# Performance work log

Measured on AMD Instinct MI355X. Metric: run time of the kernel, lower is better.

## Reference

```python
import jax, jax.numpy as jnp
from jax import lax

D_MODEL = 1024
BATCH = 4
SEQ = 8192
DEPTH = 2

HEAD_DIM = 64
N_HEADS = 16
DIL_WINDOWS = (128, 512, 2048)
DIL_RATES = (1, 4, 16)
N_DIL = 3
N_KV_HEADS = 2
CMP_STRIDE = 16
CMP_LEN = 32
CMP_HIDDEN = 128
SEL_BLOCK = 64
N_SELECT = 16
SLIDE_WINDOW = 512
D_FF = 2816
Q_BLOCK = 128
ROPE_THETA = 10000.0
EPS = 1e-6


def rms_norm(x, g):
    xf = x.astype(jnp.float32)
    y = xf * lax.rsqrt(jnp.mean(xf * xf, axis=-1, keepdims=True) + EPS)
    return (y * g.astype(jnp.float32)).astype(x.dtype)


def modulate(x, shift, scale):
    return x * (1.0 + scale) + shift


def rope(x):
    s = x.shape[1]
    half = HEAD_DIM // 2
    inv = ROPE_THETA ** (-jnp.arange(half, dtype=jnp.float32) / half)
    ang = jnp.arange(s, dtype=jnp.float32)[:, None] * inv[None, :]
    cos = jnp.cos(ang)[None, :, None, :]
    sin = jnp.sin(ang)[None, :, None, :]
    xf = x.astype(jnp.float32)
    x1, x2 = xf[..., :half], xf[..., half:]
    return jnp.concatenate([x1 * cos - x2 * sin, x1 * sin + x2 * cos], axis=-1).astype(x.dtype)


def swiglu(x, w_in, w_out):
    g, u = jnp.split(x @ w_in, 2, axis=-1)
    return (jax.nn.silu(g) * u) @ w_out


def masked_softmax(s, mask):
    s = jnp.where(mask, s, -jnp.inf)
    m = jnp.max(s, axis=-1, keepdims=True)
    m = jnp.where(jnp.isfinite(m), m, 0.0)
    p = jnp.exp(s - m)
    return p / jnp.maximum(jnp.sum(p, axis=-1, keepdims=True), 1e-30)


def _ada(mod, s):
    return mod[:, s, 0][:, None, :], mod[:, s, 1][:, None, :], 1.0 + mod[:, s, 2][:, None, :]


def banded_causal_attention(q, k, v, n_back):
    n, h, l, hd = q.shape
    nb = -(-l // Q_BLOCK)
    lp = nb * Q_BLOCK
    front = (-(-n_back // Q_BLOCK)) * Q_BLOCK
    kw = front + Q_BLOCK
    qp = jnp.pad(q, ((0, 0), (0, 0), (0, lp - l), (0, 0)))
    kp = jnp.pad(k, ((0, 0), (0, 0), (front, lp - l), (0, 0)))
    vp = jnp.pad(v, ((0, 0), (0, 0), (front, lp - l), (0, 0)))
    qi = jnp.arange(Q_BLOCK)[:, None]
    ki = jnp.arange(kw)[None, :]
    dist = front + qi - ki
    band = (dist >= 0) & (dist <= n_back)
    scale = HEAD_DIM ** -0.5

    def step(bi):
        start = bi * Q_BLOCK
        qb = lax.dynamic_slice_in_dim(qp, start, Q_BLOCK, axis=2)
        kb = lax.dynamic_slice_in_dim(kp, start, kw, axis=2)
        vb = lax.dynamic_slice_in_dim(vp, start, kw, axis=2)
        s = jnp.einsum('nhqd,nhkd->nhqk', qb, kb).astype(jnp.float32) * scale
        s = jnp.where(band & (start - front + ki >= 0), s, -jnp.inf)
        m = jnp.max(s, axis=-1, keepdims=True)
        p = jnp.exp(s - m)
        den = jnp.sum(p, axis=-1, keepdims=True)
        o = jnp.einsum('nhqk,nhkd->nhqd', (p / den).astype(vb.dtype), vb)
        return o, (m + jnp.log(den))[..., 0]

    o, lse = lax.map(step, jnp.arange(nb))
    o = jnp.moveaxis(o, 0, 2).reshape(n, h, lp, hd)[:, :, :l]
    lse = jnp.moveaxis(lse, 0, 2).reshape(n, h, lp)[:, :, :l]
    return o, lse


def dilated_attention(q, k, v, window, rate):
    b, s, h, hd = q.shape
    l = s // rate

    def to_res(t):
        return t.reshape(b, l, rate, h, hd).transpose(0, 2, 3, 1, 4).reshape(b * rate, h, l, hd)

    o, lse = banded_causal_attention(to_res(q), to_res(k), to_res(v), window // rate)
    o = o.reshape(b, rate, h, l, hd).transpose(0, 3, 1, 2, 4).reshape(b, s, h, hd)
    lse = lse.reshape(b, rate, h, l).transpose(0, 3, 1, 2).reshape(b, s, h)
    return o, lse


def dilated_mixer(u, w_qkv, q_gain, k_gain, w_o):
    b, s, _ = u.shape
    qkv = (u @ w_qkv).reshape(b, s, N_DIL, 3, N_HEADS, HEAD_DIM)
    outs, lses = [], []
    for g in range(N_DIL):
        q = rope(rms_norm(qkv[:, :, g, 0], q_gain[g]))
        k = rope(rms_norm(qkv[:, :, g, 1], k_gain[g]))
        o, lse = dilated_attention(q, k, qkv[:, :, g, 2], DIL_WINDOWS[g], DIL_RATES[g])
        outs.append(o.astype(jnp.float32))
        lses.append(lse)
    w = jax.nn.softmax(jnp.stack(lses, axis=0), axis=0)
    o = jnp.sum(w[..., None] * jnp.stack(outs, axis=0), axis=0).astype(u.dtype)
    return o.reshape(b, s, N_HEADS * HEAD_DIM) @ w_o


def shared_kv(h, shift, scale, kv_norm_g, w_kv, kv_k_gain, cmp_pos, phi_w1, phi_w2):
    b, s, _ = h.shape
    u = modulate(rms_norm(h, kv_norm_g), shift, scale)
    kv = (u @ w_kv).reshape(b, s, 3, 2, N_KV_HEADS, HEAD_DIM)
    nsb = s // CMP_STRIDE
    nper = CMP_LEN // CMP_STRIDE
    n_c = nsb - nper + 1

    def compress(t, i):
        tb = t.reshape(b, nsb, CMP_STRIDE, N_KV_HEADS, HEAD_DIM)
        blocks = jnp.concatenate([tb[:, j:j + n_c] for j in range(nper)], axis=2)
        blocks = blocks + cmp_pos[i][None, None, :, None, :]
        flat = blocks.transpose(0, 1, 3, 2, 4).reshape(b, n_c, N_KV_HEADS, CMP_LEN * HEAD_DIM)
        return jax.nn.silu(flat @ phi_w1[i]) @ phi_w2[i]

    k_cmp = rms_norm(compress(kv[:, :, 0, 0], 0), kv_k_gain[0]).transpose(0, 2, 1, 3)
    v_cmp = compress(kv[:, :, 0, 1], 1).transpose(0, 2, 1, 3)
    n_s = s // SEL_BLOCK

    def to_blocks(t):
        return t.reshape(b, n_s, SEL_BLOCK, N_KV_HEADS, HEAD_DIM).transpose(0, 3, 1, 2, 4)

    k_slc = to_blocks(rope(rms_norm(kv[:, :, 1, 0], kv_k_gain[1])))
    v_slc = to_blocks(kv[:, :, 1, 1])
    pad = ((0, 0), (0, 0), (SLIDE_WINDOW, 0), (0, 0))
    k_win = jnp.pad(rope(rms_norm(kv[:, :, 2, 0], kv_k_gain[2])).transpose(0, 2, 1, 3), pad)
    v_win = jnp.pad(kv[:, :, 2, 1].transpose(0, 2, 1, 3), pad)
    return k_cmp, v_cmp, k_slc, v_slc, k_win, v_win


def block_importance(p, n_s):
    r = SEL_BLOCK // CMP_STRIDE
    nper = CMP_LEN // CMP_STRIDE
    left = nper - 1
    n_c = p.shape[-1]
    right = r * n_s + r - n_c
    pp = jnp.pad(p, [(0, 0)] * (p.ndim - 1) + [(left, right)])
    imp = None
    for o in range(-left, r):
        w = sum(1 for m in range(r) for n in range(nper) if m - n == o)
        sl = pp[..., o + left:o + left + r * n_s:r]
        imp = w * sl if imp is None else imp + w * sl
    return imp


def nsa_mixer(u, k_cmp, v_cmp, k_slc, v_slc, k_win, v_win, w_qg, q_gain, w_o):
    b, s, _ = u.shape
    grp = N_HEADS // N_KV_HEADS
    hdim = N_HEADS * HEAD_DIM
    qg = u @ w_qg
    q = rms_norm(qg[..., :hdim].reshape(b, s, N_HEADS, HEAD_DIM), q_gain)
    gates = jax.nn.sigmoid(qg[..., hdim:].astype(jnp.float32))
    gates = gates.reshape(b, s, 3, N_KV_HEADS, grp).transpose(2, 0, 3, 4, 1)

    def to_grp(t):
        return t.reshape(b, s, N_KV_HEADS, grp, HEAD_DIM).transpose(0, 2, 3, 1, 4)

    q_nope = to_grp(q)
    q_rope = to_grp(rope(q))
    n_c = k_cmp.shape[2]
    n_s = k_slc.shape[2]
    topk = min(N_SELECT, n_s)
    cmp_end = jnp.arange(n_c) * CMP_STRIDE + CMP_LEN - 1
    blk = jnp.arange(n_s)
    qi = jnp.arange(Q_BLOCK)
    ki = jnp.arange(SLIDE_WINDOW + Q_BLOCK)[None, :]
    wdist = SLIDE_WINDOW + qi[:, None] - ki
    wband = (wdist >= 0) & (wdist < SLIDE_WINDOW)
    bi_idx = jnp.arange(b)[:, None, None, None]
    hi_idx = jnp.arange(N_KV_HEADS)[None, :, None, None]
    scale = HEAD_DIM ** -0.5

    def step(bi):
        start = bi * Q_BLOCK
        t = start + qi
        qn = lax.dynamic_slice_in_dim(q_nope, start, Q_BLOCK, axis=3)
        qr = lax.dynamic_slice_in_dim(q_rope, start, Q_BLOCK, axis=3)
        gb = lax.dynamic_slice_in_dim(gates, start, Q_BLOCK, axis=4)
        sc = jnp.einsum('bkgqd,bkcd->bkgqc', qn, k_cmp).astype(jnp.float32) * scale
        p_cmp = masked_softmax(sc, cmp_end[None, :] <= t[:, None])
        o_cmp = jnp.einsum('bkgqc,bkcd->bkgqd', p_cmp.astype(v_cmp.dtype), v_cmp)
        imp = block_importance(jnp.sum(p_cmp, axis=2), n_s)
        jt = (t // SEL_BLOCK)[:, None]
        forced = (blk == 0) | (blk == jt) | (blk == jt - 1)
        imp = jnp.where(blk > jt, -jnp.inf, jnp.where(forced, jnp.inf, imp))
        _, idx = lax.top_k(imp, topk)
        ks = k_slc[bi_idx, hi_idx, idx].reshape(b, N_KV_HEADS, Q_BLOCK, topk * SEL_BLOCK, HEAD_DIM)
        vs = v_slc[bi_idx, hi_idx, idx].reshape(b, N_KV_HEADS, Q_BLOCK, topk * SEL_BLOCK, HEAD_DIM)
        kpos = (idx[..., None] * SEL_BLOCK + jnp.arange(SEL_BLOCK)).reshape(b, N_KV_HEADS, Q_BLOCK, topk * SEL_BLOCK)
        ss = jnp.einsum('bkgqd,bkqnd->bkgqn', qr, ks).astype(jnp.float32) * scale
        p_s = masked_softmax(ss, (kpos <= t[:, None])[:, :, None])
        o_slc = jnp.einsum('bkgqn,bkqnd->bkgqd', p_s.astype(vs.dtype), vs)
        kw = lax.dynamic_slice_in_dim(k_win, start, SLIDE_WINDOW + Q_BLOCK, axis=2)
        vw = lax.dynamic_slice_in_dim(v_win, start, SLIDE_WINDOW + Q_BLOCK, axis=2)
        sw = jnp.einsum('bkgqd,bknd->bkgqn', qr, kw).astype(jnp.float32) * scale
        p_w = masked_softmax(sw, wband & (start - SLIDE_WINDOW + ki >= 0))
        o_win = jnp.einsum('bkgqn,bknd->bkgqd', p_w.astype(vw.dtype), vw)
        o = gb[0][..., None] * o_cmp + gb[1][..., None] * o_slc + gb[2][..., None] * o_win
        return o.astype(u.dtype)

    o = lax.map(step, jnp.arange(s // Q_BLOCK))
    o = o.transpose(1, 0, 4, 2, 3, 5).reshape(b, s, hdim)
    return o @ w_o


def setup_inputs(seed: int = 0) -> dict:
    key = jax.random.key(seed)
    ks = jax.random.split(key, 22)
    n_a = DEPTH // 2
    n_b = DEPTH - n_a
    d = D_MODEL
    hdim = N_HEADS * HEAD_DIM

    def nrm(k, shape, fan_in, gain=1.0):
        return jax.random.normal(k, shape, jnp.float32) * (gain * fan_in ** -0.5)

    def gain_init(k, shape):
        return 1.0 + 0.02 * jax.random.normal(k, shape, jnp.float32)

    return {
        'x': jax.random.normal(ks[0], (BATCH, SEQ, d), jnp.float32),
        'c': jax.random.normal(ks[1], (BATCH, d), jnp.float32),
        'norm_g': gain_init(ks[2], (DEPTH, 3, d)),
        'w_ada': nrm(ks[3], (DEPTH, d, 9 * d), d, 0.1),
        'b_ada': 0.01 * jax.random.normal(ks[4], (DEPTH, 9 * d), jnp.float32),
        'ffn_w_in': nrm(ks[5], (DEPTH, 2, d, 2 * D_FF), d),
        'ffn_w_out': nrm(ks[6], (DEPTH, 2, D_FF, d), D_FF),
        'a_w_qkv': nrm(ks[7], (n_a, d, N_DIL * 3 * hdim), d),
        'a_q_gain': gain_init(ks[8], (n_a, N_DIL, HEAD_DIM)),
        'a_k_gain': gain_init(ks[9], (n_a, N_DIL, HEAD_DIM)),
        'a_w_o': nrm(ks[10], (n_a, hdim, d), hdim),
        'kv_norm_g': gain_init(ks[11], (d,)),
        'w_ada_kv': nrm(ks[12], (d, 2 * d), d, 0.1),
        'b_ada_kv': 0.01 * jax.random.normal(ks[13], (2 * d,), jnp.float32),
        'w_kv': nrm(ks[14], (d, 3 * 2 * N_KV_HEADS * HEAD_DIM), d),
        'kv_k_gain': gain_init(ks[15], (3, HEAD_DIM)),
        'cmp_pos': 0.1 * jax.random.normal(ks[16], (2, CMP_LEN, HEAD_DIM), jnp.float32),
# ... rest of the reference not shown
```

## Files before the change

### kernel.hip

```cpp
#include <hip/hip_runtime.h>
#include <hip/hip_cooperative_groups.h>
#include <cstdio>
#include <cstring>
namespace cg = cooperative_groups;

#define DI __device__ __forceinline__
#define LAS __attribute__((address_space(3)))
typedef unsigned short bf16_t;
typedef short bf16x8 __attribute__((ext_vector_type(8)));
typedef short s16x4 __attribute__((ext_vector_type(4)));
typedef float f32x2 __attribute__((ext_vector_type(2)));
typedef float f32x4 __attribute__((ext_vector_type(4)));
typedef float f32x16 __attribute__((ext_vector_type(16)));
typedef unsigned u32x2 __attribute__((ext_vector_type(2)));
typedef unsigned u32x4 __attribute__((ext_vector_type(4)));
typedef __bf16 bf16x2_t __attribute__((ext_vector_type(2)));

constexpr int NB = 4, SEQ = 8192, DM = 1024, NTOK = NB * SEQ, DFF = 2816;
constexpr int MODW = 20480;
constexpr float EPSN = 1e-6f;
constexpr float SC2 = 0.125f * 1.44269504088896f;
constexpr float LN2 = 0.69314718055994531f;
constexpr int LDS_BYTES = 163840;
constexpr int BV_FFN = 4 * 5632, BV_QKV = 4 * BV_FFN, BV_KV = BV_QKV + 4 * 9216, BV_QG = BV_KV + 4 * 768;

constexpr size_t MiB = 1ull << 20;
constexpr size_t WS_WIN = 0;
constexpr size_t WS_WOUT = 44 * MiB;
constexpr size_t WS_WQKV = 66 * MiB;
constexpr size_t WS_WOA = 84 * MiB;
constexpr size_t WS_WKV = 86 * MiB;
constexpr size_t WS_WQG = 88 * MiB;
constexpr size_t WS_WOB = 91 * MiB;
constexpr size_t WS_WPHI1 = 93 * MiB;
constexpr size_t WS_WPHI2 = 95 * MiB;
constexpr size_t WS_MODP = 96 * MiB;
constexpr size_t WS_SSPA = 96 * MiB;
constexpr size_t WS_SSPB = 98 * MiB;
constexpr size_t WS_BV = 100 * MiB;
constexpr size_t WS_GS = 100 * MiB + 768 * 1024;
constexpr size_t WS_MODF = 101 * MiB;
constexpr size_t WS_ROPEC = 102 * MiB;
constexpr size_t WS_ROPES = 103 * MiB;
constexpr size_t WS_BIAS1 = 104 * MiB;
constexpr size_t WS_LSE = 105 * MiB;
constexpr size_t WS_GATES = 106 * MiB;
constexpr size_t WS_H16 = 112 * MiB;
constexpr size_t WS_BIG = 176 * MiB;
constexpr size_t WS_HID = WS_BIG;
constexpr size_t WS_QKVG = WS_BIG;
constexpr size_t WS_OACC = 368 * MiB;
constexpr size_t WS_UKV = 352 * MiB;
constexpr size_t WS_KV = 416 * MiB;
constexpr size_t WS_HC = 466 * MiB;
constexpr size_t WS_CMP = 470 * MiB;
constexpr size_t WS_QN = WS_BIG;
// ... 486 lines not shown
#pragma unroll
                for (int j = 0; j < 4; ++j) y[j] = v[i][j] * (g[j] * (1.0f + sc[j]));
                *(u32x2*)(out + (size_t)row * DM + col) = (u32x2){pk2(y[0], y[1]), pk2(y[2], y[3])}; }
            if (lane == 0) ssp[row] = ss;
        }
    }
}
DI void phase_normmod(const float* h, const float* g1, const float* mod1, bf16_t* out1, const float* g2, const float* mod2, bf16_t* out2, const int tid, const int bid, const int nblk) {
    const int lane = tid & 63, wid = tid >> 6;
    for (int row = bid * 8 + wid; row < NTOK; row += nblk * 8) {
        const int b = row >> 13; const f32x4* hr = (const f32x4*)(h + (size_t)row * DM);
        f32x4 v[4]; float ss = 0.f;
#pragma unroll
        for (int i = 0; i < 4; ++i) { v[i] = hr[lane + 64 * i]; ss += v[i][0] * v[i][0] + v[i][1] * v[i][1] + v[i][2] * v[i][2] + v[i][3] * v[i][3]; }
        ss = wave_sum(ss);
        const float rinv = rsqrtf(ss * (1.0f / DM) + EPSN);
#pragma unroll
        for (int i = 0; i < 4; ++i) { const int col = 4 * (lane + 64 * i);
            { const f32x4 g = *(const f32x4*)(g1 + col), sh = *(const f32x4*)(mod1 + (size_t)b * MODW + col), sc = *(const f32x4*)(mod1 + (size_t)b * MODW + 1024 + col);
              float y[4];
#pragma unroll
              for (int j = 0; j < 4; ++j) y[j] = v[i][j] * rinv * g[j] * (1.0f + sc[j]) + sh[j];
              *(u32x2*)(out1 + (size_t)row * DM + col) = (u32x2){pk2(y[0], y[1]), pk2(y[2], y[3])}; }
            if (out2) { const f32x4 g = *(const f32x4*)(g2 + col), sh = *(const f32x4*)(mod2 + (size_t)b * MODW + col), sc = *(const f32x4*)(mod2 + (size_t)b * MODW + 1024 + col);
              float y[4];
#pragma unroll
              for (int j = 0; j < 4; ++j) y[j] = v[i][j] * rinv * g[j] * (1.0f + sc[j]) + sh[j];
              *(u32x2*)(out2 + (size_t)row * DM + col) = (u32x2){pk2(y[0], y[1]), pk2(y[2], y[3])}; }
        }
    }
}

constexpr int ROWB = 144;
constexpr int ROWBV = 192;
#define MFMA32(a, b, c) __builtin_amdgcn_mfma_f32_32x32x16_bf16((a), (b), (c), 0, 0, 0)
DI f32x16 qk_tile(const LAS unsigned char* Kt, const bf16x8 (&Qb)[4], int r, int h) {
    f32x16 st;
#pragma unroll
    for (int i = 0; i < 16; ++i) st[i] = 0.f;
#pragma unroll
    for (int ks = 0; ks < 4; ++ks) { const bf16x8 kf = *(const LAS bf16x8*)(Kt + r * ROWB + (16 * ks + 8 * h) * 2); st = MFMA32(kf, Qb[ks], st); }
    return st;
}
template <int RB = 144>
DI void pv_tile(const LAS unsigned char* Vt, const float (&pv)[16], f32x16 (&o)[2], int lane) {
    const int h = lane >> 5, dg = (lane >> 4) & 1, i16 = lane & 15;
    const LAS unsigned char* vb = Vt + (4 * h + (i16 >> 2)) * RB + (16 * dg + 4 * (i16 & 3)) * 2;
#pragma unroll
    for (int s = 0; s < 2; ++s) {
        u32x4 pw; pw.x = pk2(pv[8 * s], pv[8 * s + 1]); pw.y = pk2(pv[8 * s + 2], pv[8 * s + 3]); pw.z = pk2(pv[8 * s + 4], pv[8 * s + 5]); pw.w = pk2(pv[8 * s + 6], pv[8 * s + 7]);
        const bf16x8 pf = __builtin_bit_cast(bf16x8, pw);
#pragma unroll
        for (int mt = 0; mt < 2; ++mt) {
            const s16x4 lo = __builtin_amdgcn_ds_read_tr16_b64_v4i16((LAS s16x4*)(vb + (16 * s) * RB + mt * 64));
            const s16x4 hi = __builtin_amdgcn_ds_read_tr16_b64_v4i16((LAS s16x4*)(vb + (16 * s + 8) * RB + mt * 64));
            const bf16x8 vf = __builtin_shufflevector(lo, hi, 0, 1, 2, 3, 4, 5, 6, 7);
            o[mt] = MFMA32(vf, pf, o[mt]);
        }
    }
}
template <bool MASKED>
DI void softmax_fx(const f32x16& st, unsigned vmask, float bias, float& lsum, float (&pv)[16]) {
    float ps = 0.f;
#pragma unroll
    for (int i = 0; i < 16; ++i) { float s = fmaf(st[i], SC2, bias); if (MASKED) s = ((vmask >> i) & 1u) ? s : -1e30f; const float pe = __builtin_amdgcn_exp2f(s); pv[i] = pe; ps += pe; }
    lsum += ps;
}
DI float softmax_shift(const float* gq, const float* gk, int lane) {
    float a = fabsf(gq[lane]), b = fabsf(gk[lane]);
    for (int o = 32; o >= 1; o >>= 1) { a = fmaxf(a, __shfl_xor(a, o, 64)); b = fmaxf(b, __shfl_xor(b, o, 64)); }
    return fmaxf(0.f, 64.0f * SC2 * a * b - 60.0f);
}

DI void qk_pair(const LAS unsigned char* Kt, const bf16x8 (&Qb)[4], int r, int h, f32x16& s0, f32x16& s1) {
#pragma unroll
    for (int i = 0; i < 16; ++i) { s0[i] = 0.f; s1[i] = 0.f; }
#pragma unroll
    for (int ks = 0; ks < 4; ++ks) { const bf16x8 k0 = *(const LAS bf16x8*)(Kt + r * ROWB + (16 * ks + 8 * h) * 2), k1 = *(const LAS bf16x8*)(Kt + (32 + r) * ROWB + (16 * ks + 8 * h) * 2);
        s0 = MFMA32(k0, Qb[ks], s0); s1 = MFMA32(k1, Qb[ks], s1); }
}
DI void pv_pair(const LAS unsigned char* Vt, const float (&p0)[16], const float (&p1)[16], f32x16 (&o)[2], int lane) {
    pv_tile<ROWBV>(Vt, p0, o, lane); pv_tile<ROWBV>(Vt + 32 * ROWBV, p1, o, lane);
}
DI void phase_dilated(KP p, LAS unsigned char* lds, int g, const int tid, const int bid, const int nblk) {
    const int R = g == 0 ? 1 : (g == 1 ? 4 : 16), nqb = (SEQ / R) / 256, nunits = NB * R * 16 * nqb;
    const bf16_t* qkv = (const bf16_t*)(p->ws + WS_QKVG); bf16_t* oacc = (bf16_t*)(p->ws + WS_OACC); float* lse = (float*)(p->ws + WS_LSE);
    const int lane = tid & 63, wid = tid >> 6, r = lane & 31, h = lane >> 5;
    LAS unsigned char* Ks = lds; LAS unsigned char* Vs = lds + 384 * ROWB; LAS unsigned char* Qs = lds + 768 * ROWB;
    const float shift = softmax_shift(p->a_q_gain + g * 64, p->a_k_gain + g * 64, lane);
    u32x4 rg[16];
    auto load_unit = [&](int un) {
        const int qb_ = un % nqb; int tmp_ = un / nqb; const int hd_ = tmp_ % 16; tmp_ /= 16; const int res_ = tmp_ % R, b_ = tmp_ / R;
        const int Q0_ = qb_ * 256, kbase_ = Q0_ - 128;
#pragma unroll
        for (int j = 0; j < 16; ++j) { const int idx = tid + 512 * j;
            const int row = idx >> 3, ch = idx & 7; const int which = row < 384 ? 0 : (row < 768 ? 1 : 2);
            const int lr = row - (which == 0 ? 0 : (which == 1 ? 384 : 768));
            const int mm = which < 2 ? kbase_ + lr : Q0_ + lr;
            u32x4 val = {0u, 0u, 0u, 0u};
            if (mm >= 0) { const size_t tok = (size_t)b_ * SEQ + (size_t)mm * R + res_; const int col = (which == 0 ? 1024 : (which == 1 ? 2048 : 0)) + hd_ * 64 + ch * 8;
                val = *(const u32x4*)(qkv + tok * 3072 + col); }
            rg[j] = val; }
    };
    const bool swz = ((nblk & 7) == 0) && (nunits % nblk == 0);
    const int nit = (nunits + nblk - 1) / nblk;
    auto unit_of = [&](int i) { return swz ? (bid & 7) * (nunits >> 3) + i * (nblk >> 3) + (bid >> 3) : i * nblk + bid; };
    if (unit_of(0) < nunits) load_unit(unit_of(0));
    for (int it = 0; it < nit; ++it) {
        const int unit = unit_of(it); if (unit >= nunits) break;
        const int qb = unit % nqb; int tmp = unit / nqb; const int hd = tmp % 16; tmp /= 16; const int res = tmp % R, b = tmp / R;
        const int Q0 = qb * 256, kbase = Q0 - 128;
#pragma unroll
        for (int j = 0; j < 16; ++j) { const int idx = tid + 512 * j; *(LAS u32x4*)(lds + (idx >> 3) * ROWB + (idx & 7) * 16) = rg[j]; }
        __syncthreads();
        if (it + 1 < nit && unit_of(it + 1) < nunits) load_unit(unit_of(it + 1));
// ... 5 lines not shown
        for (int i = 0; i < 16; ++i) { o[0][i] = 0.f; o[1][i] = 0.f; }
        const int qm = Q0 + 32 * wid + r;
        for (int tt = 0; tt < 5; ++tt) {
            const int jt = wid + tt; const int k0 = kbase + 32 * jt;
            if (k0 + 31 < 0) continue;
            const f32x16 st = qk_tile(Ks + jt * 32 * ROWB, Qb, r, h);
            float pv[16];
            if (tt == 0 || tt == 4) {
                unsigned vmask = 0u;
#pragma unroll
                for (int i = 0; i < 16; ++i) { const int km = k0 + crow(i, h); const bool ok = (km <= qm) && (qm - km <= 128); vmask |= ok ? (1u << i) : 0u; }
                softmax_fx<true>(st, vmask, -shift, lsum, pv);
            } else softmax_fx<false>(st, 0u, -shift, lsum, pv);
            pv_tile(Vs + jt * 32 * ROWB, pv, o, lane);
        }
        const float ltot = lsum + __shfl_xor(lsum, 32, 64);
        const float inv = 1.0f / ltot; const float lse_cur = (shift + log2f(ltot)) * LN2;
        const size_t tok = (size_t)b * SEQ + (size_t)qm * R + res;
        float wp = 0.f, wc2 = 1.f, lse_new = lse_cur;
        if (g > 0) { const float lp = lse[tok * 16 + hd]; const float mxl = fmaxf(lp, lse_cur); lse_new = mxl + logf(__expf(lp - mxl) + __expf(lse_cur - mxl)); wp = __expf(lp - lse_new); wc2 = __expf(lse_cur - lse_new); }
        bf16_t* op = oacc + tok * DM + hd * 64;
#pragma unroll
        for (int mt = 0; mt < 2; ++mt)
#pragma unroll
            for (int ig = 0; ig < 4; ++ig) { const int d0 = 32 * mt + 8 * ig + 4 * h;
                float v0 = o[mt][4 * ig] * inv * wc2, v1 = o[mt][4 * ig + 1] * inv * wc2, v2 = o[mt][4 * ig + 2] * inv * wc2, v3 = o[mt][4 * ig + 3] * inv * wc2;
                if (g > 0) { const u32x2 pr = *(const u32x2*)(op + d0); v0 += wp * bf_lo(pr.x); v1 += wp * bf_hi(pr.x); v2 += wp * bf_lo(pr.y); v3 += wp * bf_hi(pr.y); }
                *(u32x2*)(op + d0) = (u32x2){pk2(v0, v1), pk2(v2, v3)}; }
        if (h == 0) lse[tok * 16 + hd] = lse_new;
        __syncthreads();
    }
}

constexpr int NSA_KVBUF = 128 * ROWB + 128 * ROWBV;
constexpr int NSA_PSUM = 2 * NSA_KVBUF;
constexpr int NSA_IMP = NSA_PSUM + 8 * 4 * 512 * 4;
constexpr int NSA_SEL = NSA_IMP + 8 * 128 * 4;
template <int CH, bool WHOLE = false, class F>
DI void stream_keys(const int tid, const bf16_t* Kg, const bf16_t* Vg, int key_lo, int nch, LAS unsigned char* lds, F&& fn) {
    static_assert(CH == 128, "ring image is laid out for 128-key chunks");
    constexpr int BUF = NSA_KVBUF, KBLK = 128 * 9 / 64, NBLK = KBLK + 128 * 12 / 64, NIT = (NBLK + 7) / 8;
    const int wid = __builtin_amdgcn_readfirstlane(tid >> 6), lane = tid & 63;
    auto issue = [&](int c, LAS unsigned char* buf) {
#pragma unroll
        for (int i = 0; i < NIT; ++i) { const int blk = i * 8 + wid;
            if (blk < NBLK) { const int L = blk * 64 + lane; const bool isv = blk >= KBLK; const int Lr = L - (isv ? 128 * 9 : 0); const int ppr = isv ? 12 : 9; const int row = Lr / ppr, ch = Lr - row * ppr;
                const bf16_t* srcp = (isv ? Vg : Kg) + (size_t)(key_lo + c * CH + row) * 64 + (ch >= 8 ? 0 : ch) * 8;
                __builtin_amdgcn_global_load_lds((const unsigned*)srcp, (LAS unsigned*)(buf + blk * 1024), 16, 0, 0); } }
    };
    issue(0, lds);
    for (int c = 0; c < nch; ++c) {
        LAS unsigned char* buf = lds + (c & 1) * BUF;
        asm volatile("s_waitcnt vmcnt(0)" ::: "memory");
        __syncthreads();
        if (c + 1 < nch) issue(c + 1, lds + ((c + 1) & 1) * BUF);
        if (WHOLE) fn(key_lo + c * CH, buf, buf + CH * ROWB);
        else {
#pragma unroll 1
        for (int t2 = 0; t2 < CH / 64; ++t2) fn(key_lo + c * CH + t2 * 64, buf + t2 * 64 * ROWB, buf + CH * ROWB + t2 * 64 * ROWBV); }
    }
    __syncthreads();
}
DI void load_q(bf16x8 (&Qb)[4], const bf16_t* q, size_t tok, int head, int h) {
#pragma unroll
    for (int ks = 0; ks < 4; ++ks) Qb[ks] = *(const bf16x8*)(q + tok * DM + head * 64 + 16 * ks + 8 * h);
}
DI void phase_nsa(KP p, LAS unsigned char* lds, const int tid, const int bid, const int nblk) {
    const bf16_t* kvb = (const bf16_t*)(p->ws + WS_KV); const bf16_t* cmpb = (const bf16_t*)(p->ws + WS_CMP);
    const bf16_t* qn = (const bf16_t*)(p->ws + WS_QN); const bf16_t* qr = (const bf16_t*)(p->ws + WS_QR);
    const float* gates = (const float*)(p->ws + WS_GATES); bf16_t* outp = (bf16_t*)(p->ws + WS_UKV);
    const int lane = tid & 63, wid = tid >> 6, r = lane & 31, h = lane >> 5, ql = r >> 3, hl = r & 7;
    LAS float* psw = (LAS float*)(lds + NSA_PSUM + wid * 4 * 512 * 4);
    LAS float* impw = (LAS float*)(lds + NSA_IMP + wid * 128 * 4);
    LAS unsigned long long* selw = (LAS unsigned long long*)(lds + NSA_SEL + wid * 64);
    const int nunits = NB * 2 * (SEQ / 32);
    const float shc = __int_as_float(__builtin_amdgcn_readfirstlane(__float_as_int(softmax_shift(p->b_q_gain, p->kv_k_gain, lane))));
    const float shs = __int_as_float(__builtin_amdgcn_readfirstlane(__float_as_int(softmax_shift(p->b_q_gain, p->kv_k_gain + 64, lane))));
    const float shw = __int_as_float(__builtin_amdgcn_readfirstlane(__float_as_int(softmax_shift(p->b_q_gain, p->kv_k_gain + 128, lane))));
    for (int it = 0; it * nblk < nunits; ++it) {
        const int bi = (it & 1) ? (nblk - 1 - bid) : bid;
        const int unit = it * nblk + bi;
        if (unit >= nunits) continue;
        const int qb = unit >> 3, b = (unit >> 1) & 3, kvh = unit & 1;
        const int t0 = qb * 32, tw = t0 + 4 * wid, t = tw + ql;
        const size_t tok = (size_t)b * SEQ + t; const int head = kvh * 8 + hl;
        bf16x8 Qb[4];
        {
            load_q(Qb, qn, tok, head, h);
            const bf16_t* Kc = cmpb + (size_t)(b * 2 + kvh) * 512 * 64; const bf16_t* Vc = cmpb + (size_t)4096 * 64 + (size_t)(b * 2 + kvh) * 512 * 64;
            const int ncv = t0 / 16 + 1 > 511 ? 511 : t0 / 16 + 1; const int nch = (ncv + 127) / 128;
            for (int i = lane; i < 4 * 512; i += 64) psw[i] = 0.f;
            float lsum = 0.f;
// ... 52 lines not shown
            const int rank0 = (int)__popcll(beq0 & ltm), rank1 = (int)__popcll(beq0) + (int)__popcll(beq1 & ltm);
            const bool sel0 = fsel[0] || (cand[0] && key[0] > prefix) || (eq0 && rank0 < remaining), sel1 = fsel[1] || (cand[1] && key[1] > prefix) || (eq1 && rank1 < remaining);
            const unsigned long long blo = __ballot(sel0), bhi = __ballot(sel1);
            if (ql == q4) { sello = blo; selhi = bhi; }
        }
        (void)impw;
        (void)selw;
        { LAS float* stash = (LAS float*)(lds + wid * 8192);
#pragma unroll
          for (int i = 0; i < 32; ++i) psw[i * 64 + lane] = stash[i * 64 + lane]; }
        __syncthreads();
        load_q(Qb, qr, tok, head, h);
        {
            const bf16_t* Kg = kvb + (size_t)((((1 * 2 + 0) * 4 + b) * 2 + kvh)) * SEQ * 64; const bf16_t* Vg = kvb + (size_t)((((1 * 2 + 1) * 4 + b) * 2 + kvh)) * SEQ * 64;
            const int nch = (t0 + 32 + 127) / 128;
            float lsum = 0.f; f32x16 o[2];
#pragma unroll
            for (int i = 0; i < 16; ++i) { o[0][i] = 0.f; o[1][i] = 0.f; }
            stream_keys<128, true>(tid, Kg, Vg, 0, nch, lds, [&](int k0, const LAS unsigned char* Kt, const LAS unsigned char* Vt) {
                if (k0 > tw + 3) return;
                const int bj = k0 >> 6;
                const bool selx = ((bj < 64 ? (sello >> bj) : (selhi >> (bj - 64))) & 1ull) != 0ull, sely = ((bj < 64 ? (sello >> (bj + 1)) : (selhi >> (bj - 63))) & 1ull) != 0ull;
                const bool anyx = __ballot(selx) != 0ull, anyy = (k0 + 64 <= tw + 3) && (__ballot(sely) != 0ull);
                if (anyx && anyy) {
                    f32x16 s0, s1, s2, s3; qk_pair(Kt, Qb, r, h, s0, s1); qk_pair(Kt + 64 * ROWB, Qb, r, h, s2, s3);
                    float p0[16], p1[16], p2[16], p3[16];
                    const float bx = selx ? -shs : -1e30f, by = sely ? -shs : -1e30f;
                    if (k0 + 127 > tw) {
                        unsigned vm0 = 0u, vm1 = 0u, vm2 = 0u, vm3 = 0u;
#pragma unroll
                        for (int i = 0; i < 16; ++i) { const int kp = k0 + crow(i, h); vm0 |= (kp <= t) ? (1u << i) : 0u; vm1 |= (kp + 32 <= t) ? (1u << i) : 0u; vm2 |= (kp + 64 <= t) ? (1u << i) : 0u; vm3 |= (kp + 96 <= t) ? (1u << i) : 0u; }
                        softmax_fx<true>(s0, vm0, bx, lsum, p0); softmax_fx<true>(s1, vm1, bx, lsum, p1); softmax_fx<true>(s2, vm2, by, lsum, p2); softmax_fx<true>(s3, vm3, by, lsum, p3);
                    } else { softmax_fx<false>(s0, 0u, bx, lsum, p0); softmax_fx<false>(s1, 0u, bx, lsum, p1); softmax_fx<false>(s2, 0u, by, lsum, p2); softmax_fx<false>(s3, 0u, by, lsum, p3); }
                    pv_pair(Vt, p0, p1, o, lane); pv_pair(Vt + 64 * ROWBV, p2, p3, o, lane);
                } else if (anyx || anyy) {
                    const int off = anyx ? 0 : 64; const int kk = k0 + off; const bool sel = anyx ? selx : sely;
                    f32x16 s0, s1; qk_pair(Kt + off * ROWB, Qb, r, h, s0, s1);
                    float p0[16], p1[16];
                    const float bias = sel ? -shs : -1e30f;
                    if (kk + 63 > tw) {
                        unsigned vm0 = 0u, vm1 = 0u;
#pragma unroll
                        for (int i = 0; i < 16; ++i) { const int kp = kk + crow(i, h); vm0 |= (kp <= t) ? (1u << i) : 0u; vm1 |= (kp + 32 <= t) ? (1u << i) : 0u; }
                        softmax_fx<true>(s0, vm0, bias, lsum, p0); softmax_fx<true>(s1, vm1, bias, lsum, p1);
                    } else { softmax_fx<false>(s0, 0u, bias, lsum, p0); softmax_fx<false>(s1, 0u, bias, lsum, p1); }
                    pv_pair(Vt + off * ROWBV, p0, p1, o, lane);
                }
            });
            const float ltot = lsum + __shfl_xor(lsum, 32, 64);
            const float sc = gates[tok * 48 + 16 + head] / fmaxf(ltot, 1e-30f);
#pragma unroll
            for (int i = 0; i < 16; ++i) { psw[i * 64 + lane] += sc * o[0][i]; psw[(16 + i) * 64 + lane] += sc * o[1][i]; }
        }
        {
            const bf16_t* Kg = kvb + (size_t)((((2 * 2 + 0) * 4 + b) * 2 + kvh)) * SEQ * 64; const bf16_t* Vg = kvb + (size_t)((((2 * 2 + 1) * 4 + b) * 2 + kvh)) * SEQ * 64;
            const int lo = t0 - 511 < 0 ? 0 : ((t0 - 511) & ~127); const int nch = (t0 + 32 - lo + 127) / 128;
            float lsum = 0.f; f32x16 o[2];
#pragma unroll
            for (int i = 0; i < 16; ++i) { o[0][i] = 0.f; o[1][i] = 0.f; }
            stream_keys<128>(tid, Kg, Vg, lo, nch, lds, [&](int k0, const LAS unsigned char* Kt, const LAS unsigned char* Vt) {
                if (k0 > tw + 3 || k0 + 63 < tw - 511) return;
                f32x16 s0, s1; qk_pair(Kt, Qb, r, h, s0, s1);
                float p0[16], p1[16];
                if (k0 + 63 > tw || k0 < tw + 3 - 511) {
                    unsigned vm0 = 0u, vm1 = 0u;
#pragma unroll
                    for (int i = 0; i < 16; ++i) { const int kp = k0 + crow(i, h); vm0 |= (kp <= t && t - kp < 512) ? (1u << i) : 0u; vm1 |= (kp + 32 <= t && t - kp - 32 < 512) ? (1u << i) : 0u; }
                    softmax_fx<true>(s0, vm0, -shw, lsum, p0); softmax_fx<true>(s1, vm1, -shw, lsum, p1);
                } else { softmax_fx<false>(s0, 0u, -shw, lsum, p0); softmax_fx<false>(s1, 0u, -shw, lsum, p1); }
                pv_pair(Vt, p0, p1, o, lane);
            });
            const float ltot = lsum + __shfl_xor(lsum, 32, 64);
            const float sc = gates[tok * 48 + 32 + head] / fmaxf(ltot, 1e-30f);
            bf16_t* op = outp + tok * DM + head * 64;
#pragma unroll
            for (int mt = 0; mt < 2; ++mt)
#pragma unroll
                for (int ig = 0; ig < 4; ++ig) { const int d0 = 32 * mt + 8 * ig + 4 * h; float w[4];
#pragma unroll
// ... 51 lines not shown
            asm volatile("s_waitcnt vmcnt(0)" ::: "memory");
            const unsigned og = xb_add(&bar[XB_TOP], 1u);
            const unsigned tg = og / nx;
            if (og + 1u == (tg + 1u) * nx) xb_add(&bar[XB_TOPGEN], 1u);
            else XB_SPIN(xb_ld(&bar[XB_TOPGEN]) == tg, bar);
            __builtin_amdgcn_fence(__ATOMIC_ACQUIRE, "agent");
            xb_add(&bar[XB_XGEN(b.x)], 1u);
            asm volatile("s_waitcnt vmcnt(0)" ::: "memory");
        } else {
            XB_SPIN(xb_ld(&bar[XB_XGEN(b.x)]) == gen, bar);
            __builtin_amdgcn_fence(__ATOMIC_ACQUIRE, "agent");
            asm volatile("s_waitcnt vmcnt(0)" ::: "memory");
        }
    }
    __syncthreads();
}

DI const float* modp(KP p, int l, int sub, int which) { return (const float*)(p->ws + WS_MODF) + l * 9216 + sub * 3072 + which * 1024; }
template <class Epi>
DI void run_gemm(const int tid, LAS unsigned char* lds, const bf16_t* A, int lda, const bf16_t* Bt, int ldb, int M, int N, int K, const Epi& E, int G, int c) {
    int Kv = K; asm volatile("" : "+s"(Kv));
    pg8::Gemm g; g.A = A; g.Bt = Bt; g.M = M; g.N = N; g.K = Kv; g.lda = lda; g.ldb = ldb;
    if (lda == 64) { g.kstepA = 256 * 64 * 2; g.hstepA = 128 * 64 * 2; g.tstepA = (size_t)(K / 64) * (256 * 64 * 2); }
    else { g.kstepA = 128; g.hstepA = (size_t)128 * lda * 2; g.tstepA = (size_t)256 * lda * 2; }
    pg8::StaticOrder S; S.init(M, N, G, c);
    pg8::gemm_phase<Epi>(lds, g, S, E, tid);
}
constexpr int NPHASE = 21;
__global__ void __launch_bounds__(512, 2) mega(const Params p_unused) {
    KP p0 = (KP)__builtin_amdgcn_kernarg_segment_ptr();
    extern __shared__ __attribute__((aligned(16))) unsigned char shm[];
    LAS unsigned char* lds = (LAS unsigned char*)shm;
    cg::grid_group grid = cg::this_grid();
    volatile LAS unsigned* xst = (volatile LAS unsigned*)(lds + 163824);
    if (threadIdx.x == 0) { xst[0] = 0u; xst[1] = 0u; xst[2] = 0u; xst[3] = 0u; }
    __syncthreads();
    const XcdBarrier xb = xcd_barrier_post((unsigned*)(p0->ws + WS_BAR), xst);
    const int ph_hi = p0->ph_hi;
    const int wid_s = __builtin_amdgcn_readfirstlane((int)threadIdx.x >> 6);
    { int tid0 = threadIdx.x, bc0 = blockIdx.x, G0 = gridDim.x; asm volatile("" : "+v"(tid0)); asm volatile("" : "+s"(bc0)); asm volatile("" : "+s"(G0)); phase_prep(p0, lds, tid0, bc0, G0); }
    grid.sync();
    for (int phi = 1; phi < ph_hi; ++phi) {
        int ph = phi;
#ifdef PROBE_PH
        if (phi > PROBE_PH) ph = phi - 1;
#endif
        KP p = p0; asm volatile("" : "+s"(p));
        unsigned char* ws = p->ws;
        const float* cosT = (const float*)(ws + WS_ROPEC); const float* sinT = (const float*)(ws + WS_ROPES);
        bf16_t* U = (bf16_t*)(p->out); bf16_t* HID = (bf16_t*)(ws + WS_HID); unsigned short* H16 = (unsigned short*)(ws + WS_H16);
        float* ssq = (float*)(ws + WS_SSPA); const float* bv = (const float*)(ws + WS_BV); const float* gsv = (const float*)(ws + WS_GS);
        unsigned zz = 0u; asm volatile("" : "+v"(zz));
        int tid = (wid_s << 6) | (int)__builtin_amdgcn_mbcnt_hi(~0u, __builtin_amdgcn_mbcnt_lo(~0u, zz)), bc = blockIdx.x, G = gridDim.x;
        asm volatile("" : "+v"(tid)); asm volatile("" : "+s"(bc)); asm volatile("" : "+s"(G));
        if (phi > 1) xcd_barrier(xb, tid);
        switch (ph) {
        case 1: phase_modfinal(p, tid, bc, G); break;
        case 2: phase_bias(p, lds, tid, bc, G); break;
        case 3: { EpiSwiGLU e{HID, ssq + 0 * NTOK, bv + 0 * BV_FFN}; run_gemm(tid, lds, U, DM, (const bf16_t*)(ws + WS_WIN) + (size_t)0 * 5632 * DM, DM, NTOK, 5632, DM, e, G, bc); } break;
        case 4: { EpiResidN<false, true> e{p->x, H16, modp(p, 0, 0, 2), 0.5f, ssq + 1 * NTOK, U, gsv + 1 * 4096, U, gsv + 1 * 4096}; run_gemm(tid, lds, HID, 64, (const bf16_t*)(ws + WS_WOUT) + (size_t)0 * DM * DFF, DFF, NTOK, DM, DFF, e, G, bc); } break;
        case 5: case 7: case 9: { const int g = (ph - 5) >> 1;
            EpiQKV e{(bf16_t*)(ws + WS_QKVG), p->a_q_gain + g * 64, p->a_k_gain + g * 64, cosT, sinT, ssq + 1 * NTOK, bv + BV_QKV, g * 3072};
            run_gemm(tid, lds, U, DM, (const bf16_t*)(ws + WS_WQKV) + (size_t)g * 3072 * DM, DM, NTOK, 3072, DM, e, G, bc); } break;
        case 6: case 8: case 10: phase_dilated(p, lds, (ph - 6) >> 1, tid, bc, G); break;
        case 11: { EpiResidN<false, false> e{H16, H16, modp(p, 0, 1, 2), 1.0f, ssq + 2 * NTOK, U, gsv + 2 * 4096, U, gsv + 2 * 4096}; run_gemm(tid, lds, (const bf16_t*)(ws + WS_OACC), DM, (const bf16_t*)(ws + WS_WOA), DM, NTOK, DM, DM, e, G, bc); } break;
        case 12: { EpiSwiGLU e{HID, ssq + 2 * NTOK, bv + 1 * BV_FFN}; run_gemm(tid, lds, U, DM, (const bf16_t*)(ws + WS_WIN) + (size_t)1 * 5632 * DM, DM, NTOK, 5632, DM, e, G, bc); } break;
        case 13: { EpiResidN<true, false> e{H16, H16, modp(p, 0, 2, 2), 0.5f, ssq + 3 * NTOK, U, gsv + 3 * 4096, (bf16_t*)(ws + WS_UKV), gsv + 4 * 4096}; run_gemm(tid, lds, HID, 64, (const bf16_t*)(ws + WS_WOUT) + (size_t)1 * DM * DFF, DFF, NTOK, DM, DFF, e, G, bc); } break;
        case 14: { EpiKV ek{(bf16_t*)(ws + WS_KV), p->kv_k_gain, cosT, sinT, ssq + 3 * NTOK, bv + BV_KV}; run_gemm(tid, lds, (const bf16_t*)(ws + WS_UKV), DM, (const bf16_t*)(ws + WS_WKV), DM, NTOK, 768, DM, ek, G, bc);
                   EpiSwiGLU e{HID, ssq + 3 * NTOK, bv + 2 * BV_FFN}; run_gemm(tid, lds, U, DM, (const bf16_t*)(ws + WS_WIN) + (size_t)2 * 5632 * DM, DM, NTOK, 5632, DM, e, G, bc); } break;
        case 15: { if (bc < 32) { const int which = bc >> 4; EpiCmp1 ec{(bf16_t*)(ws + WS_HC) + (size_t)which * 4096 * 256, (const float*)(ws + WS_BIAS1) + which * 128};
                       run_gemm(tid, lds, (const bf16_t*)(ws + WS_KV) + (size_t)which * 4096 * 1024, 1024, (const bf16_t*)(ws + WS_WPHI1) + (size_t)which * 256 * 2048, 2048, 4096, 256, 2048, ec, 16, bc & 15); }
                   EpiResidN<false, false> e{H16, H16, modp(p, 1, 0, 2), 0.5f, ssq + 5 * NTOK, U, gsv + 5 * 4096, U, gsv + 5 * 4096}; run_gemm(tid, lds, HID, 64, (const bf16_t*)(ws + WS_WOUT) + (size_t)2 * DM * DFF, DFF, NTOK, DM, DFF, e, G, bc); } break;
        case 16: { if (bc < 16) { EpiCmp2<true> ec{(bf16_t*)(ws + WS_CMP), p->kv_k_gain};
                       run_gemm(tid, lds, (const bf16_t*)(ws + WS_HC), 256, (const bf16_t*)(ws + WS_WPHI2), 256, 4096, 256, 256, ec, 16, bc & 15); }
                   else if (bc < 32) { EpiCmp2<false> ec{(bf16_t*)(ws + WS_CMP) + (size_t)4096 * 64, p->kv_k_gain};
                       run_gemm(tid, lds, (const bf16_t*)(ws + WS_HC) + (size_t)4096 * 256, 256, (const bf16_t*)(ws + WS_WPHI2) + (size_t)256 * 256, 256, 4096, 256, 256, ec, 16, bc & 15); }
                   EpiQG e{(bf16_t*)(ws + WS_QN), (bf16_t*)(ws + WS_QR), (float*)(ws + WS_GATES), p->b_q_gain, cosT, sinT, ssq + 5 * NTOK, bv + BV_QG};
                   run_gemm(tid, lds, U, DM, (const bf16_t*)(ws + WS_WQG), DM, NTOK, 1280, DM, e, G, bc); } break;
        case 17: phase_nsa(p, lds, tid, bc, G); break;
        case 18: { EpiResidN<false, false> e{H16, H16, modp(p, 1, 1, 2), 1.0f, ssq + 6 * NTOK, U, gsv + 6 * 4096, U, gsv + 6 * 4096}; run_gemm(tid, lds, (const bf16_t*)(ws + WS_UKV), DM, (const bf16_t*)(ws + WS_WOB), DM, NTOK, DM, DM, e, G, bc); } break;
        case 19: { EpiSwiGLU e{HID, ssq + 3 * NTOK + 3 * NTOK, bv + 3 * BV_FFN}; run_gemm(tid, lds, U, DM, (const bf16_t*)(ws + WS_WIN) + (size_t)3 * 5632 * DM, DM, NTOK, 5632, DM, e, G, bc); } break;
        case 20: { EpiResid e{H16, p->out, modp(p, 1, 2, 2), 0.5f}; run_gemm(tid, lds, HID, 64, (const bf16_t*)(ws + WS_WOUT) + (size_t)3 * DM * DFF, DFF, NTOK, DM, DFF, e, G, bc); } break;
        default: break;
        }
    }
}

static void set_job(Job& j, const float* src, bf16_t* dst, int nsrc, int ksrc, int kdst, int ndst, int perm) { j.src = src; j.dst = dst; j.nsrc = nsrc; j.ksrc = ksrc; j.kdst = kdst; j.ndst = ndst; j.perm = perm; j.pad = 0; }
extern "C" void kernel_launch(void* const* d_in, const int* in_sizes, int n_in, void* d_out, int out_size, void* d_ws, size_t ws_size, hipStream_t stream) {
    static int grid_blocks = 0;
    if (grid_blocks == 0) {
        if (n_in != 22 || ws_size < WS_NEED) { fprintf(stderr, "kernel_launch: unexpected inputs (%d) or workspace (%zu)\n", n_in, ws_size); grid_blocks = -1; return; }
        int dev = 0, cus = 0, per_cu = 0;
        (void)hipGetDevice(&dev); (void)hipDeviceGetAttribute(&cus, hipDeviceAttributeMultiprocessorCount, dev);
        if (hipFuncSetAttribute((const void*)mega, hipFuncAttributeMaxDynamicSharedMemorySize, LDS_BYTES) != hipSuccess) { fprintf(stderr, "kernel_launch: hipFuncSetAttribute failed\n"); grid_blocks = -1; return; }
        if (hipOccupancyMaxActiveBlocksPerMultiprocessor(&per_cu, (const void*)mega, 512, LDS_BYTES) != hipSuccess || per_cu < 1) { fprintf(stderr, "kernel_launch: occupancy query says %d\n", per_cu); per_cu = 1; }
        (void)hipGetLastError();
        grid_blocks = cus * 1;
    }
    if (grid_blocks < 0) return;
    Params p; memset(&p, 0, sizeof(p));
    const float* const* in = (const float* const*)d_in;
    p.x = in[0]; p.c = in[1]; p.norm_g = in[2]; p.w_ada = in[3]; p.b_ada = in[4]; p.ffn_w_in = in[5]; p.ffn_w_out = in[6]; p.a_w_qkv = in[7]; p.a_q_gain = in[8]; p.a_k_gain = in[9];
    p.a_w_o = in[10]; p.kv_norm_g = in[11]; p.w_ada_kv = in[12]; p.b_ada_kv = in[13]; p.w_kv = in[14]; p.kv_k_gain = in[15]; p.cmp_pos = in[16]; p.phi_w1 = in[17]; p.phi_w2 = in[18];
    p.b_w_qg = in[19]; p.b_q_gain = in[20]; p.b_w_o = in[21];
    p.out = (float*)d_out; p.ws = (unsigned char*)d_ws;
    unsigned char* ws = (unsigned char*)d_ws;
    int j = 0;
// ... 19 lines not shown
```

Baseline: 5.332 ms.

## Use uniform 144-byte LDS row stride for V in NSA and move cmp2 blocks

Drops the separate 192-byte V row stride in the NSA streaming ring so K and V share the 144-byte padded row layout. This shrinks the ring buffer and lowers the kernel's LDS reservation, and the cross-stage status words move to the new end of LDS. Separately, the compressed-key second-stage GEMM work in phase 16 moves from block ids 0-31 to 128-159 to spread that extra work across other blocks. The narrower stride may bring back LDS bank conflicts on the transposed V reads that the wider stride was presumably added to avoid.

```diff
diff --git a/kernel.hip b/kernel.hip
--- a/kernel.hip
+++ b/kernel.hip
@@ -21,7 +21,7 @@
 constexpr float EPSN = 1e-6f;
 constexpr float SC2 = 0.125f * 1.44269504088896f;
 constexpr float LN2 = 0.69314718055994531f;
-constexpr int LDS_BYTES = 163840;
+constexpr int LDS_BYTES = 151552;
 constexpr int BV_FFN = 4 * 5632, BV_QKV = 4 * BV_FFN, BV_KV = BV_QKV + 4 * 9216, BV_QG = BV_KV + 4 * 768;
 
 constexpr size_t MiB = 1ull << 20;
@@ -574,7 +574,6 @@
 }
 
 constexpr int ROWB = 144;
-constexpr int ROWBV = 192;
 #define MFMA32(a, b, c) __builtin_amdgcn_mfma_f32_32x32x16_bf16((a), (b), (c), 0, 0, 0)
 DI f32x16 qk_tile(const LAS unsigned char* Kt, const bf16x8 (&Qb)[4], int r, int h) {
     f32x16 st;
@@ -584,18 +583,17 @@
     for (int ks = 0; ks < 4; ++ks) { const bf16x8 kf = *(const LAS bf16x8*)(Kt + r * ROWB + (16 * ks + 8 * h) * 2); st = MFMA32(kf, Qb[ks], st); }
     return st;
 }
-template <int RB = 144>
 DI void pv_tile(const LAS unsigned char* Vt, const float (&pv)[16], f32x16 (&o)[2], int lane) {
     const int h = lane >> 5, dg = (lane >> 4) & 1, i16 = lane & 15;
-    const LAS unsigned char* vb = Vt + (4 * h + (i16 >> 2)) * RB + (16 * dg + 4 * (i16 & 3)) * 2;
+    const LAS unsigned char* vb = Vt + (4 * h + (i16 >> 2)) * ROWB + (16 * dg + 4 * (i16 & 3)) * 2;
 #pragma unroll
     for (int s = 0; s < 2; ++s) {
         u32x4 pw; pw.x = pk2(pv[8 * s], pv[8 * s + 1]); pw.y = pk2(pv[8 * s + 2], pv[8 * s + 3]); pw.z = pk2(pv[8 * s + 4], pv[8 * s + 5]); pw.w = pk2(pv[8 * s + 6], pv[8 * s + 7]);
         const bf16x8 pf = __builtin_bit_cast(bf16x8, pw);
 #pragma unroll
         for (int mt = 0; mt < 2; ++mt) {
-            const s16x4 lo = __builtin_amdgcn_ds_read_tr16_b64_v4i16((LAS s16x4*)(vb + (16 * s) * RB + mt * 64));
-            const s16x4 hi = __builtin_amdgcn_ds_read_tr16_b64_v4i16((LAS s16x4*)(vb + (16 * s + 8) * RB + mt * 64));
+            const s16x4 lo = __builtin_amdgcn_ds_read_tr16_b64_v4i16((LAS s16x4*)(vb + (16 * s) * ROWB + mt * 64));
+            const s16x4 hi = __builtin_amdgcn_ds_read_tr16_b64_v4i16((LAS s16x4*)(vb + (16 * s + 8) * ROWB + mt * 64));
             const bf16x8 vf = __builtin_shufflevector(lo, hi, 0, 1, 2, 3, 4, 5, 6, 7);
             o[mt] = MFMA32(vf, pf, o[mt]);
         }
@@ -622,7 +620,7 @@
         s0 = MFMA32(k0, Qb[ks], s0); s1 = MFMA32(k1, Qb[ks], s1); }
 }
 DI void pv_pair(const LAS unsigned char* Vt, const float (&p0)[16], const float (&p1)[16], f32x16 (&o)[2], int lane) {
-    pv_tile<ROWBV>(Vt, p0, o, lane); pv_tile<ROWBV>(Vt + 32 * ROWBV, p1, o, lane);
+    pv_tile(Vt, p0, o, lane); pv_tile(Vt + 32 * ROWB, p1, o, lane);
 }
 DI void phase_dilated(KP p, LAS unsigned char* lds, int g, const int tid, const int bid, const int nblk) {
     const int R = g == 0 ? 1 : (g == 1 ? 4 : 16), nqb = (SEQ / R) / 256, nunits = NB * R * 16 * nqb;
@@ -694,20 +692,19 @@
     }
 }
 
-constexpr int NSA_KVBUF = 128 * ROWB + 128 * ROWBV;
+constexpr int NSA_KVBUF = 2 * 128 * ROWB;
 constexpr int NSA_PSUM = 2 * NSA_KVBUF;
 constexpr int NSA_IMP = NSA_PSUM + 8 * 4 * 512 * 4;
 constexpr int NSA_SEL = NSA_IMP + 8 * 128 * 4;
 template <int CH, bool WHOLE = false, class F>
 DI void stream_keys(const int tid, const bf16_t* Kg, const bf16_t* Vg, int key_lo, int nch, LAS unsigned char* lds, F&& fn) {
-    static_assert(CH == 128, "ring image is laid out for 128-key chunks");
-    constexpr int BUF = NSA_KVBUF, KBLK = 128 * 9 / 64, NBLK = KBLK + 128 * 12 / 64, NIT = (NBLK + 7) / 8;
+    constexpr int BUF = 2 * CH * ROWB, NBLK = 2 * CH * 9 / 64, NIT = (NBLK + 7) / 8;
     const int wid = __builtin_amdgcn_readfirstlane(tid >> 6), lane = tid & 63;
     auto issue = [&](int c, LAS unsigned char* buf) {
 #pragma unroll
         for (int i = 0; i < NIT; ++i) { const int blk = i * 8 + wid;
-            if (blk < NBLK) { const int L = blk * 64 + lane; const bool isv = blk >= KBLK; const int Lr = L - (isv ? 128 * 9 : 0); const int ppr = isv ? 12 : 9; const int row = Lr / ppr, ch = Lr - row * ppr;
-                const bf16_t* srcp = (isv ? Vg : Kg) + (size_t)(key_lo + c * CH + row) * 64 + (ch >= 8 ? 0 : ch) * 8;
+            if (blk < NBLK) { const int L = blk * 64 + lane; const bool isv = blk >= NBLK / 2; const int Lr = L - (isv ? CH * 9 : 0); const int row = Lr / 9, ch = Lr - row * 9;
+                const bf16_t* srcp = (isv ? Vg : Kg) + (size_t)(key_lo + c * CH + row) * 64 + (ch == 8 ? 0 : ch) * 8;
                 __builtin_amdgcn_global_load_lds((const unsigned*)srcp, (LAS unsigned*)(buf + blk * 1024), 16, 0, 0); } }
     };
     issue(0, lds);
@@ -719,7 +716,7 @@
         if (WHOLE) fn(key_lo + c * CH, buf, buf + CH * ROWB);
         else {
 #pragma unroll 1
-        for (int t2 = 0; t2 < CH / 64; ++t2) fn(key_lo + c * CH + t2 * 64, buf + t2 * 64 * ROWB, buf + CH * ROWB + t2 * 64 * ROWBV); }
+        for (int t2 = 0; t2 < CH / 64; ++t2) fn(key_lo + c * CH + t2 * 64, buf + t2 * 64 * ROWB, buf + CH * ROWB + t2 * 64 * ROWB); }
     }
     __syncthreads();
 }
@@ -838,7 +835,7 @@
                         for (int i = 0; i < 16; ++i) { const int kp = k0 + crow(i, h); vm0 |= (kp <= t) ? (1u << i) : 0u; vm1 |= (kp + 32 <= t) ? (1u << i) : 0u; vm2 |= (kp + 64 <= t) ? (1u << i) : 0u; vm3 |= (kp + 96 <= t) ? (1u << i) : 0u; }
                         softmax_fx<true>(s0, vm0, bx, lsum, p0); softmax_fx<true>(s1, vm1, bx, lsum, p1); softmax_fx<true>(s2, vm2, by, lsum, p2); softmax_fx<true>(s3, vm3, by, lsum, p3);
                     } else { softmax_fx<false>(s0, 0u, bx, lsum, p0); softmax_fx<false>(s1, 0u, bx, lsum, p1); softmax_fx<false>(s2, 0u, by, lsum, p2); softmax_fx<false>(s3, 0u, by, lsum, p3); }
-                    pv_pair(Vt, p0, p1, o, lane); pv_pair(Vt + 64 * ROWBV, p2, p3, o, lane);
+                    pv_pair(Vt, p0, p1, o, lane); pv_pair(Vt + 64 * ROWB, p2, p3, o, lane);
                 } else if (anyx || anyy) {
                     const int off = anyx ? 0 : 64; const int kk = k0 + off; const bool sel = anyx ? selx : sely;
                     f32x16 s0, s1; qk_pair(Kt + off * ROWB, Qb, r, h, s0, s1);
@@ -850,7 +847,7 @@
                         for (int i = 0; i < 16; ++i) { const int kp = kk + crow(i, h); vm0 |= (kp <= t) ? (1u << i) : 0u; vm1 |= (kp + 32 <= t) ? (1u << i) : 0u; }
                         softmax_fx<true>(s0, vm0, bias, lsum, p0); softmax_fx<true>(s1, vm1, bias, lsum, p1);
                     } else { softmax_fx<false>(s0, 0u, bias, lsum, p0); softmax_fx<false>(s1, 0u, bias, lsum, p1); }
-                    pv_pair(Vt + off * ROWBV, p0, p1, o, lane);
+                    pv_pair(Vt + off * ROWB, p0, p1, o, lane);
                 }
             });
             const float ltot = lsum + __shfl_xor(lsum, 32, 64);
@@ -968,7 +965,7 @@
     extern __shared__ __attribute__((aligned(16))) unsigned char shm[];
     LAS unsigned char* lds = (LAS unsigned char*)shm;
     cg::grid_group grid = cg::this_grid();
-    volatile LAS unsigned* xst = (volatile LAS unsigned*)(lds + 163824);
+    volatile LAS unsigned* xst = (volatile LAS unsigned*)(lds + 147456);
     if (threadIdx.x == 0) { xst[0] = 0u; xst[1] = 0u; xst[2] = 0u; xst[3] = 0u; }
     __syncthreads();
     const XcdBarrier xb = xcd_barrier_post((unsigned*)(p0->ws + WS_BAR), xst);
@@ -1007,9 +1004,10 @@
         case 15: { if (bc < 32) { const int which = bc >> 4; EpiCmp1 ec{(bf16_t*)(ws + WS_HC) + (size_t)which * 4096 * 256, (const float*)(ws + WS_BIAS1) + which * 128};
                        run_gemm(tid, lds, (const bf16_t*)(ws + WS_KV) + (size_t)which * 4096 * 1024, 1024, (const bf16_t*)(ws + WS_WPHI1) + (size_t)which * 256 * 2048, 2048, 4096, 256, 2048, ec, 16, bc & 15); }
                    EpiResidN<false, false> e{H16, H16, modp(p, 1, 0, 2), 0.5f, ssq + 5 * NTOK, U, gsv + 5 * 4096, U, gsv + 5 * 4096}; run_gemm(tid, lds, HID, 64, (const bf16_t*)(ws + WS_WOUT) + (size_t)2 * DM * DFF, DFF, NTOK, DM, DFF, e, G, bc); } break;
-        case 16: { if (bc < 16) { EpiCmp2<true> ec{(bf16_t*)(ws + WS_CMP), p->kv_k_gain};
+        case 16: { if (bc >= 128 && bc < 144) { EpiCmp2<true> ec{
+(bf16_t*)(ws + WS_CMP), p->kv_k_gain};
                        run_gemm(tid, lds, (const bf16_t*)(ws + WS_HC), 256, (const bf16_t*)(ws + WS_WPHI2), 256, 4096, 256, 256, ec, 16, bc & 15); }
-                   else if (bc < 32) { EpiCmp2<false> ec{(bf16_t*)(ws + WS_CMP) + (size_t)4096 * 64, p->kv_k_gain};
+                   else if (bc >= 144 && bc < 160) { EpiCmp2<false> ec{(bf16_t*)(ws + WS_CMP) + (size_t)4096 * 64, p->kv_k_gain};
                        run_gemm(tid, lds, (const bf16_t*)(ws + WS_HC) + (size_t)4096 * 256, 256, (const bf16_t*)(ws + WS_WPHI2) + (size_t)256 * 256, 256, 4096, 256, 256, ec, 16, bc & 15); }
                    EpiQG e{(bf16_t*)(ws + WS_QN), (bf16_t*)(ws + WS_QR), (float*)(ws + WS_GATES), p->b_q_gain, cosT, sinT, ssq + 5 * NTOK, bv + BV_QG};
                    run_gemm(tid, lds, U, DM, (const bf16_t*)(ws + WS_WQG), DM, NTOK, 1280, DM, e, G, bc); } break;
```

New measurement: 5.238 ms. No clear change (-1.8%).
